# Performance work log

Hardware: AMD Instinct MI355X
Metric: run time of the kernel (lower is better)

The kernel has to match this reference:

```python
import math
import jax, jax.numpy as jnp
from jax import lax

D_MODEL = 1024
BATCH = 8
SEQ = 2048
DEPTH = 4
DEC_BATCH = 128
DEC_SEQ = 8
PAST_LEN = 16384

N_MIXERS = 3
N_LAYERS_A = (DEPTH + 2) // 3
N_LAYERS_B = (DEPTH + 1) // 3
N_LAYERS_C = DEPTH // 3
D_FF = 4 * D_MODEL
CONV_W = 4
NORM_EPS = 1e-6

D_LRU = D_MODEL
LRU_BLOCKS = 8
LRU_BLOCK = D_LRU // LRU_BLOCKS
LRU_C = 8.0

D_SSM = 2 * D_MODEL
SSM_HEADDIM = 64
SSM_HEADS = D_SSM // SSM_HEADDIM
SSM_GROUPS = 8
SSM_HPG = SSM_HEADS // SSM_GROUPS
SSM_STATE = 128
SSM_CONV_DIM = D_SSM + 2 * SSM_GROUPS * SSM_STATE
SSM_IN = D_SSM + SSM_CONV_DIM + SSM_HEADS
SSM_CHUNK = 128
SSM_NORM_EPS = 1e-5

RWKV_HEAD = 64
RWKV_HEADS = D_MODEL // RWKV_HEAD
D_DECAY_LORA = 64
D_AAA_LORA = 64
D_GATE_LORA = 128
GN_EPS = 64e-5


def rmsnorm(x, w):
    xf = x.astype(jnp.float32)
    y = xf * lax.rsqrt(jnp.mean(xf * xf, axis=-1, keepdims=True) + NORM_EPS)
    return (y * w.astype(jnp.float32)).astype(x.dtype)


def causal_conv(x, buf, w, b):
    L = x.shape[1]
    xp = jnp.concatenate([buf.astype(x.dtype), x], axis=1)
    y = b + xp[:, 0:L] * w[0]
    for k in range(1, CONV_W):
        y = y + xp[:, k:k + L] * w[k]
    return y, xp[:, -(CONV_W - 1):]


def _lin_combine(e1, e2):
    a1, b1 = e1
    a2, b2 = e2
    return a1 * a2, a2 * b1 + b2


def rglru_mixer(u, conv_buf, h0, start_pos, w_in, conv_w, conv_b, w_r, b_r, w_i, b_i, lam, w_out):
    bsz, L, _ = u.shape
    f32 = jnp.float32
    xb, gate = jnp.split(u @ w_in, 2, axis=-1)
    xc, new_buf = causal_conv(xb, conv_buf, conv_w, conv_b)
    xblk = xc.reshape(bsz, L, LRU_BLOCKS, LRU_BLOCK)
    r = jax.nn.sigmoid(jnp.einsum("blhi,hij->blhj", xblk, w_r).reshape(bsz, L, D_LRU) + b_r)
    i = jax.nn.sigmoid(jnp.einsum("blhi,hij->blhj", xblk, w_i).reshape(bsz, L, D_LRU) + b_i)
    log_a = -LRU_C * r.astype(f32) * jax.nn.softplus(-lam.astype(f32))
    reset = ((start_pos + jnp.arange(L)) == 0)[None, :, None]
    a = jnp.where(reset, 0.0, jnp.exp(log_a))
    mult = jnp.where(reset, 1.0, jnp.sqrt(-jnp.expm1(2.0 * log_a)))
    bterm = mult * (i * xc).astype(f32)
    bterm = bterm.at[:, 0].add(a[:, 0] * h0.astype(f32))
    _, h = lax.associative_scan(_lin_combine, (a, bterm), axis=1)
    y = (h * jax.nn.gelu(gate.astype(f32))).astype(u.dtype)
    return y @ w_out, new_buf, h[:, -1].astype(h0.dtype)


def ssd_chunked(x, dt, A, B, C, s0):
    f32 = jnp.float32
    bsz, L = x.shape[:2]
    q = SSM_CHUNK if L % SSM_CHUNK == 0 else L
    nc = L // q
    xc = x.reshape(bsz, nc, q, SSM_GROUPS, SSM_HPG, SSM_HEADDIM).astype(f32)
    dtc = dt.reshape(bsz, nc, q, SSM_GROUPS, SSM_HPG).astype(f32)
    Bc = B.reshape(bsz, nc, q, SSM_GROUPS, SSM_STATE).astype(f32)
    Cc = C.reshape(bsz, nc, q, SSM_GROUPS, SSM_STATE).astype(f32)
    acs = jnp.cumsum(dtc * A, axis=2)
    xdt = xc * dtc[..., None]
    seg = acs[:, :, :, None] - acs[:, :, None, :]
    mask = jnp.tril(jnp.ones((q, q), bool))[:, :, None, None]
    Ldec = jnp.exp(jnp.where(mask, seg, -jnp.inf))
    CB = jnp.einsum("bcign,bcjgn->bcijg", Cc, Bc)
    y_diag = jnp.einsum("bcijg,bcijge,bcjgep->bcigep", CB, Ldec, xdt)
    decay_end = jnp.exp(acs[:, :, -1:] - acs)
    st = jnp.einsum("bcjgn,bcjge,bcjgep->bcgepn", Bc, decay_end, xdt)
    chunk_decay = jnp.exp(acs[:, :, -1])

    def step(s, inp):
        dec, st_c = inp
        return s * dec[..., None, None] + st_c, s

    s_fin, s_start = lax.scan(step, s0.astype(f32),
                              (jnp.moveaxis(chunk_decay, 1, 0), jnp.moveaxis(st, 1, 0)))
    s_start = jnp.moveaxis(s_start, 0, 1)
    y_off = jnp.einsum("bcign,bcige,bcgepn->bcigep", Cc, jnp.exp(acs), s_start)
    y = (y_diag + y_off).reshape(bsz, L, SSM_GROUPS, SSM_HPG, SSM_HEADDIM)
    return y, s_fin


def mamba2_mixer(u, conv_buf, ssm0, w_in, conv_w, conv_b, dt_bias, a_log, d_skip, norm_w, w_out):
    bsz, L, _ = u.shape
    f32 = jnp.float32
    z, xbc, dt = jnp.split(u @ w_in, [D_SSM, D_SSM + SSM_CONV_DIM], axis=-1)
    xbc, new_buf = causal_conv(xbc, conv_buf, conv_w, conv_b)
    xbc = jax.nn.silu(xbc)
    xs, Bm, Cm = jnp.split(xbc, [D_SSM, D_SSM + SSM_GROUPS * SSM_STATE], axis=-1)
    xs = xs.reshape(bsz, L, SSM_GROUPS, SSM_HPG, SSM_HEADDIM)
    Bm = Bm.reshape(bsz, L, SSM_GROUPS, SSM_STATE)
    Cm = Cm.reshape(bsz, L, SSM_GROUPS, SSM_STATE)
    dt = jax.nn.softplus(dt.astype(f32) + dt_bias.astype(f32)).reshape(bsz, L, SSM_GROUPS, SSM_HPG)
    A = -jnp.exp(a_log.astype(f32)).reshape(SSM_GROUPS, SSM_HPG)
    s0 = ssm0.reshape(bsz, SSM_GROUPS, SSM_HPG, SSM_HEADDIM, SSM_STATE)
    y, s_fin = ssd_chunked(xs, dt, A, Bm, Cm, s0)
    y = y + d_skip.astype(f32).reshape(SSM_GROUPS, SSM_HPG, 1) * xs.astype(f32)
    yg = (y.reshape(bsz, L, D_SSM) * jax.nn.silu(z.astype(f32))).reshape(bsz, L, SSM_GROUPS, D_SSM // SSM_GROUPS)
    yg = yg * lax.rsqrt(jnp.mean(yg * yg, axis=-1, keepdims=True) + SSM_NORM_EPS)
    yg = (yg.reshape(bsz, L, D_SSM) * norm_w.astype(f32)).astype(u.dtype)
    s_fin = s_fin.reshape(bsz, SSM_HEADS, SSM_HEADDIM, SSM_STATE).astype(ssm0.dtype)
    return yg @ w_out, new_buf, s_fin


def rwkv7_mixer(u, shift0, wkv0, mu, w_rkv, w0, w_w1, w_w2, a0, w_a1, w_a2, w_g1, w_g2,
                k_k, k_a, r_k, lnx_w, lnx_b, w_out):
    bsz, L, _ = u.shape
    f32 = jnp.float32
    prev = jnp.concatenate([shift0[:, None].astype(u.dtype), u[:, :-1]], axis=1)
    xm = u[None] + (prev - u)[None] * mu[:, None, None, :]
    r, k, v = jnp.einsum("sbld,sde->sble", xm[:3], w_rkv)
    xw, xa, xg = xm[3], xm[4], xm[5]
    w_log = -jax.nn.softplus(-(w0 + jnp.tanh(xw @ w_w1) @ w_w2)) - 0.5
    decay = jnp.exp(-jnp.exp(w_log.astype(f32)))
    a = jax.nn.sigmoid(a0 + (xa @ w_a1) @ w_a2)
    g = jax.nn.sigmoid(xg @ w_g1) @ w_g2

    def heads(t):
        return t.reshape(bsz, L, RWKV_HEADS, RWKV_HEAD).astype(f32)

    kk = heads(k * k_k)
    kk = kk / jnp.maximum(jnp.linalg.norm(kk, axis=-1, keepdims=True), 1e-12)
    k = k * (1.0 + (a - 1.0) * k_a)
    r_h, k_h, v_h, a_h, w_h = heads(r), heads(k), heads(v), heads(a), heads(decay)

    def step(S, inp):
        r_t, k_t, v_t, kk_t, a_t, w_t = inp
        sa = jnp.einsum("bhvk,bhk->bhv", S, kk_t)
        S = (S * w_t[:, :, None, :] - sa[..., None] * (kk_t * a_t)[:, :, None, :]
             + v_t[..., None] * k_t[:, :, None, :])
        return S, jnp.einsum("bhvk,bhk->bhv", S, r_t)

    seq = tuple(jnp.moveaxis(t, 1, 0) for t in (r_h, k_h, v_h, kk, a_h, w_h))
    S_fin, o = lax.scan(step, wkv0.astype(f32), seq)
    o = jnp.moveaxis(o, 0, 1)
    mean = jnp.mean(o, axis=-1, keepdims=True)
    var = jnp.mean(jnp.square(o - mean), axis=-1, keepdims=True)
    o = ((o - mean) * lax.rsqrt(var + GN_EPS)).reshape(bsz, L, D_MODEL) * lnx_w + lnx_b
    bonus = (jnp.sum(r_h * k_h * r_k, axis=-1, keepdims=True) * v_h).reshape(bsz, L, D_MODEL)
    out = ((o + bonus) * g).astype(u.dtype)
    return out @ w_out, u[:, -1], S_fin.astype(wkv0.dtype)


def sqrelu_mlp(u, w1, w2):
    return jnp.square(jax.nn.relu(u @ w1)) @ w2


def run_trunk(x, lru_conv, lru_h, ssm_conv, ssm_state, rw_shift, rw_wkv, start_pos, p):
    n_lc, n_lh, n_sc, n_ss, n_rs, n_rw = [], [], [], [], [], []
    ia = ib = ic = 0
    for layer in range(DEPTH):
        u = rmsnorm(x, p["norm_mix"][layer])
        kind = layer % N_MIXERS
        if kind == 0:
            out, cb, h = rglru_mixer(u, lru_conv[ia], lru_h[ia], start_pos,
                                     p["lru_w_in"][ia], p["lru_conv_w"][ia], p["lru_conv_b"][ia],
                                     p["lru_w_r"][ia], p["lru_b_r"][ia], p["lru_w_i"][ia], p["lru_b_i"][ia],
                                     p["lru_lambda"][ia], p["lru_w_out"][ia])
            n_lc.append(cb)
            n_lh.append(h)
            ia += 1
        elif kind == 1:
            out, cb, s = mamba2_mixer(u, ssm_conv[ib], ssm_state[ib],
                                      p["ssm_w_in"][ib], p["ssm_conv_w"][ib], p["ssm_conv_b"][ib],
                                      p["ssm_dt_bias"][ib], p["ssm_a_log"][ib], p["ssm_d"][ib],
                                      p["ssm_norm_w"][ib], p["ssm_w_out"][ib])
            n_sc.append(cb)
            n_ss.append(s)
            ib += 1
        else:
            out, sh, S = rwkv7_mixer(u, rw_shift[ic], rw_wkv[ic],
                                     p["rwkv_mu"][ic], p["rwkv_w_rkv"][ic], p["rwkv_w0"][ic],
                                     p["rwkv_w_w1"][ic], p["rwkv_w_w2"][ic], p["rwkv_a0"][ic],
                                     p["rwkv_w_a1"][ic], p["rwkv_w_a2"][ic], p["rwkv_w_g1"][ic],
                                     p["rwkv_w_g2"][ic], p["rwkv_k_k"][ic], p["rwkv_k_a"][ic],
                                     p["rwkv_r_k"][ic], p["rwkv_lnx_w"][ic], p["rwkv_lnx_b"][ic],
                                     p["rwkv_w_out"][ic])
            n_rs.append(sh)
            n_rw.append(S)
            ic += 1
        x = x + out.astype(x.dtype)
        x = x + sqrelu_mlp(rmsnorm(x, p["norm_ffn"][layer]), p["ffn_w1"][layer], p["ffn_w2"][layer]).astype(x.dtype)
# ... rest of the reference not shown
```

## Files before the change

### kernel.hip

```cpp
#include <hip/hip_runtime.h>
#include <hip/hip_cooperative_groups.h>
#include <stdint.h>
#include <stdio.h>
#include <string.h>
namespace cg = cooperative_groups;

typedef unsigned short bf16_t;
typedef __attribute__((ext_vector_type(8))) short bf16x8;
typedef __attribute__((ext_vector_type(16))) float f32x16;

#define DI __device__ __forceinline__

constexpr int T_ = 17408;
constexpr int TP_ = 16384;
constexpr int NTHR = 256;
constexpr int MT_ = T_ / 128;

enum {
  I_XP = 0, I_XS, I_ST_LC, I_ST_LH, I_ST_SC, I_ST_SS, I_ST_RS, I_ST_RW,
  I_NMIX, I_NFFN, I_NFIN,
  I_LRU_WIN, I_LRU_CW, I_LRU_CB, I_LRU_WR, I_LRU_BR, I_LRU_WI, I_LRU_BI, I_LRU_LAM, I_LRU_WOUT,
  I_SSM_WIN, I_SSM_CW, I_SSM_CB, I_SSM_DTB, I_SSM_ALOG, I_SSM_D, I_SSM_NW, I_SSM_WOUT,
  I_RW_MU, I_RW_WRKV, I_RW_W0, I_RW_WW1, I_RW_WW2, I_RW_A0, I_RW_WA1, I_RW_WA2, I_RW_WG1, I_RW_WG2,
  I_RW_KK, I_RW_KA, I_RW_RK, I_RW_LNW, I_RW_LNB, I_RW_WOUT,
// ... 4 lines not shown
constexpr size_t O_LC_P = O_Y + (size_t)T_ * 1024;
constexpr size_t O_LC_S = O_LC_P + 2 * 8 * 3 * 1024;
constexpr size_t O_LH_P = O_LC_S + 2 * 128 * 3 * 1024;
constexpr size_t O_LH_S = O_LH_P + 2 * 8 * 1024;
constexpr size_t O_SC_P = O_LH_S + 2 * 128 * 1024;
constexpr size_t O_SC_S = O_SC_P + 8 * 3 * 4096;
constexpr size_t O_SS_P = O_SC_S + 128 * 3 * 4096;
constexpr size_t O_SS_S = O_SS_P + (size_t)8 * 32 * 64 * 128;
constexpr size_t O_RS_P = O_SS_S + (size_t)128 * 32 * 64 * 128;
constexpr size_t O_RS_S = O_RS_P + 8 * 1024;
constexpr size_t O_RW_P = O_RS_S + 128 * 1024;
constexpr size_t O_RW_S = O_RW_P + 8 * 16 * 64 * 64;

constexpr size_t W_X = 0;
constexpr size_t W_U = W_X + (size_t)T_ * 1024 * 4;
constexpr size_t W_WT = W_U + (size_t)T_ * 1024 * 2;
constexpr size_t WA_IN = 0;
constexpr size_t WA_G = WA_IN + 2 * 2048 * 1024;
constexpr size_t WA_OUT = WA_G + 2 * 2048 * 128;
constexpr size_t WB_XBC = WA_OUT + 2 * 1024 * 1024;
constexpr size_t WB_Z = WB_XBC + 4128 * 1024;
constexpr size_t WB_OUT = WB_Z + 2048 * 1024;
constexpr size_t WC_RKV = WB_OUT + 1024 * 2048;
constexpr size_t WC_L1 = WC_RKV + 3 * 1024 * 1024;
constexpr size_t WC_W2 = WC_L1 + 256 * 1024;
constexpr size_t WC_A2 = WC_W2 + 1024 * 64;
constexpr size_t WC_G2 = WC_A2 + 1024 * 64;
constexpr size_t WC_OUT = WC_G2 + 1024 * 128;
constexpr size_t WF_1 = WC_OUT + 1024 * 1024;
constexpr size_t WF_2 = WF_1 + (size_t)4 * 4096 * 1024;
constexpr size_t W_WT_ELEMS = WF_2 + (size_t)4 * 4096 * 1024;
constexpr size_t W_S = W_WT + W_WT_ELEMS * 2;
constexpr size_t SZ_TD2 = (size_t)T_ * 1024 * 2;
constexpr size_t SZ_TD4 = (size_t)T_ * 1024 * 4;
constexpr size_t S_HB = W_S;
constexpr size_t SA_XB = W_S;
constexpr size_t SA_GT = SA_XB + SZ_TD2;
constexpr size_t SA_XC = SA_GT + SZ_TD2;
constexpr size_t SA_AA = SA_XC + SZ_TD2;
constexpr size_t SA_BB = SA_AA + SZ_TD4;
constexpr size_t SA_CP = SA_BB + SZ_TD4;
constexpr size_t SA_CS = SA_CP + 8 * 64 * 1024 * 4;
constexpr size_t SB_XBCP = W_S;
constexpr size_t SB_Y = W_S;
constexpr size_t SB_XBC = SB_XBCP + SZ_TD2 * 4;
constexpr size_t SB_DT = SB_XBC + SZ_TD2 * 4;
constexpr size_t SC_UP = W_S;
constexpr size_t SC_O = W_S;
constexpr size_t SC_R = SC_UP + SZ_TD2;
constexpr size_t SC_K = SC_R + SZ_TD2;
constexpr size_t SC_V = SC_K + SZ_TD2;
constexpr size_t SC_LH = SC_V + SZ_TD2;
constexpr size_t SC_WD = SC_LH + (size_t)T_ * 256 * 2;
constexpr size_t SC_AA = SC_WD + SZ_TD4;
constexpr size_t SC_G = SC_AA + SZ_TD2;
constexpr size_t SC_END = SC_G + SZ_TD2;
static_assert(SC_END <= (size_t)536870912, "ws overflow C");
static_assert(SB_DT + (size_t)T_ * 32 * 4 <= (size_t)536870912, "ws overflow B");
static_assert(SA_CS + 8 * 64 * 1024 * 4 <= (size_t)536870912, "ws overflow A");

constexpr int SMEM_BYTES = 80384;
constexpr size_t W_BAR = (size_t)536870912 - 65536;

struct Params {
  const float* in[N_IN];
  float* out;
  char* ws;
  int ph_begin, ph_end;
};

DI float bf2f(bf16_t h) { return __uint_as_float(((unsigned)h) << 16); }
DI bf16_t f2bf(float f) {
  unsigned u = __float_as_uint(f);
  u += 0x7FFFu + ((u >> 16) & 1u);
  return (bf16_t)(u >> 16);
}
DI unsigned pack2(float a, float b) { return (unsigned)f2bf(a) | ((unsigned)f2bf(b) << 16); }
DI void unpack8(const uint4 v, float (&f)[8]) {
  f[0] = __uint_as_float(v.x << 16); f[1] = __uint_as_float(v.x & 0xFFFF0000u);
  f[2] = __uint_as_float(v.y << 16); f[3] = __uint_as_float(v.y & 0xFFFF0000u);
  f[4] = __uint_as_float(v.z << 16); f[5] = __uint_as_float(v.z & 0xFFFF0000u);
  f[6] = __uint_as_float(v.w << 16); f[7] = __uint_as_float(v.w & 0xFFFF0000u);
}
DI uint4 pack8(const float (&f)[8]) {
  return make_uint4(pack2(f[0], f[1]), pack2(f[2], f[3]), pack2(f[4], f[5]), pack2(f[6], f[7]));
}
DI void load8f(const float* p, float (&f)[8]) {
  float4 a = *(const float4*)p, b = *(const float4*)(p + 4);
  f[0] = a.x; f[1] = a.y; f[2] = a.z; f[3] = a.w; f[4] = b.x; f[5] = b.y; f[6] = b.z; f[7] = b.w;
}
DI void store8f(float* p, const float (&f)[8]) {
  *(float4*)p = make_float4(f[0], f[1], f[2], f[3]);
  *(float4*)(p + 4) = make_float4(f[4], f[5], f[6], f[7]);
}
DI float sigmoidf_(float x) { return 1.f / (1.f + __expf(-x)); }
DI float siluf_(float x) { return x / (1.f + __expf(-x)); }
DI float tanhf_(float y) { return 1.f - 2.f / (1.f + __expf(2.f * y)); }
DI float geluf_(float x) { return 0.5f * x * (1.f + tanhf_(0.7978845608028654f * (x + 0.044715f * x * x * x))); }
DI float softplusf_(float x) { return fmaxf(x, 0.f) + log1pf(__expf(-fabsf(x))); }
DI float wave_sum(float v) {
#pragma unroll
  for (int o = 32; o >= 1; o >>= 1) v += __shfl_xor(v, o, 64);
  return v;
}
template <int CTRL> DI float dppf(float x) {
  return __int_as_float(__builtin_amdgcn_update_dpp(0, __float_as_int(x), CTRL, 0xf, 0xf, false));
}
template <int N> DI float red_lanes(float x) {
  x += dppf<0xB1>(x);
  x += dppf<0x4E>(x);
  if (N >= 8) x += dppf<0x141>(x);
  if (N >= 16) x += dppf<0x140>(x);
  return x;
}
DI void tok_info(int t, int& seq, int& l, int& L) {
  if (t < TP_) { seq = t >> 11; l = t & 2047; L = 2048; }
  else { int u = t - TP_; seq = 8 + (u >> 3); l = u & 7; L = 8; }
}
DI int opq(int x) { asm volatile("" : "+v"(x)); return x; }
#define TIDX opq((int)threadIdx.x)
DI f32x16 mfma32(bf16x8 a, bf16x8 b, f32x16 c) { return __builtin_amdgcn_mfma_f32_32x32x16_bf16(a, b, c, 0, 0, 0); }


#define XB_TMO      128
#define XB_XCNT(j)  (256  + 64 * (j))
#define XB_XSUB(j)  (1280 + 64 * (j))
#define XB_XGEN(j)  (2304 + 64 * (j))
#define XB_TOP      3328
#define XB_TOPGEN   3392
#define XCD_BAR_WORDS 3456
#define XB_SPIN_CAP (1u << 22)
#define LAS __attribute__((address_space(3)))
DI unsigned xb_ld(unsigned* p) { return __hip_atomic_load(p, __ATOMIC_RELAXED, __HIP_MEMORY_SCOPE_AGENT); }
DI unsigned xb_add(unsigned* p, unsigned v) { return __hip_atomic_fetch_add(p, v, __ATOMIC_RELAXED, __HIP_MEMORY_SCOPE_AGENT); }
DI unsigned xb_xcc_id() { return (unsigned)__builtin_amdgcn_s_getreg((3 << 11) | 20) & 0xFu; }
#define XB_SPIN(cond, bar) do { unsigned _sp = 0; while (cond) { __builtin_amdgcn_s_sleep(1); \
    if ((++_sp & 255u) == 0u) { if (xb_ld(&(bar)[XB_TMO])) break; if (_sp > XB_SPIN_CAP) { atomicAdd(&(bar)[XB_TMO], 1u); break; } } } } while (0)
struct XcdBarrier { unsigned* bar; unsigned x; volatile LAS unsigned* st; };
DI XcdBarrier xcd_barrier_post(unsigned* bar, volatile LAS unsigned* st) {
  XcdBarrier b; b.bar = bar; b.x = xb_xcc_id(); b.st = st;
  if (threadIdx.x == 0) st[2] = xb_add(&bar[XB_XCNT(b.x)], 1u);
  return b;
}
DI void xcd_barrier_complete(unsigned* bar, unsigned x, unsigned& nloc, unsigned& nx) {
  const unsigned G = gridDim.x * gridDim.y * gridDim.z;
  unsigned sum, cnt, mine, sp = 0u;
  for (;;) {
    sum = 0u; cnt = 0u; mine = 0u;
#pragma unroll
    for (unsigned j = 0; j < 16; ++j) { const unsigned c = xb_ld(&bar[XB_XCNT(j)]); sum += c; cnt += (c > 0u) ? 1u : 0u; mine = (j == x) ? c : mine; }
    if (sum == G) break;
    __builtin_amdgcn_s_sleep(1);
    if ((++sp & 255u) == 0u) { if (xb_ld(&bar[XB_TMO])) break; if (sp > XB_SPIN_CAP) { atomicAdd(&bar[XB_TMO], 1u); break; } }
  }
  nloc = mine > 0u ? mine : 1u; nx = cnt > 0u ? cnt : 1u;
}
DI void xcd_barrier(const XcdBarrier& b) {
  asm volatile("s_waitcnt vmcnt(0)" ::: "memory");
  __syncthreads();
  if (threadIdx.x == 0) {
    unsigned* bar = b.bar;
    __builtin_amdgcn_s_waitcnt(0);
    unsigned nloc = b.st[0], nx = b.st[1];
    if (nloc == 0u) { xcd_barrier_complete(bar, b.x, nloc, nx); b.st[0] = nloc; b.st[1] = nx; }
    const unsigned old = xb_add(&bar[XB_XSUB(b.x)], 1u);
    const unsigned gen = old / nloc;
// ... 477 lines not shown
      X[i] = (i < np) ? xp[i] : xs[i - np];
  }
  float* tile = (float*)smem;
  int toff = 0;
  for (int jn = 0; jn < N_TJOBS; ++jn) {
    const TJob tj = get_tjob(p, jn);
    const int nkt = tj.K >> 6, nnt = (tj.N + 63) >> 6;
    const int ntiles = nkt * nnt;
    const int start = (((int)blockIdx.x - (toff % G)) + G) % G;
    for (int t = start; t < ntiles; t += G) {
      const int kt = t / nnt, nt = t - kt * nnt;
      const int k0 = kt * 64, n0 = nt * 64;
      __syncthreads();
#pragma unroll 4
      for (int i = 0; i < 16; ++i) {
        const int k = i * 4 + (tid >> 6), n = tid & 63;
        float v = 0.f;
        if (n0 + n < tj.N) v = tj.src[(size_t)(k0 + k) * tj.src_ld + n0 + n];
        tile[k * 65 + n] = v;
      }
      __syncthreads();
      const int n = tid >> 2, kq = tid & 3;
      if (n0 + n < tj.N) {
        int nrow = n0 + n;
        if (tj.kind) {
          const int ch = tj.n_off + n0 + n;
          nrow = (ch >> 6) * 128 + ((ch >> 5) & 1) * 64 + (tj.kind - 1) * 32 + (ch & 31);
        }
        float f[8], g[8];
#pragma unroll
        for (int e = 0; e < 8; ++e) { f[e] = tile[(kq * 16 + e) * 65 + n]; g[e] = tile[(kq * 16 + 8 + e) * 65 + n]; }
        uint4* d = (uint4*)(tj.dst + (size_t)nrow * tj.K + k0 + kq * 16);
        d[0] = pack8(f); d[1] = pack8(g);
      }
    }
    toff += ntiles;
  }
}

DI void ph_rmsnorm(const Params& p, int mode, const float* w) {
  const int tid_ = TIDX; const int lane = tid_ & 63;
  const int gw = blockIdx.x * 4 + (tid_ >> 6), nw = gridDim.x * 4;
  const float* X = (const float*)(p.ws + W_X);
  bf16_t* U = (bf16_t*)(p.ws + W_U);
  bf16_t* UP = (bf16_t*)(p.ws + SC_UP);
  float4 wv[4];
#pragma unroll
  for (int i = 0; i < 4; ++i) wv[i] = ((const float4*)w)[lane + 64 * i];
  for (int row = gw; row < T_; row += nw) {
    const float4* xr = (const float4*)(X + (size_t)row * 1024);
    float4 v[4]; float ss = 0.f;
#pragma unroll
    for (int i = 0; i < 4; ++i) { v[i] = xr[lane + 64 * i]; ss += v[i].x * v[i].x + v[i].y * v[i].y + v[i].z * v[i].z + v[i].w * v[i].w; }
    ss = wave_sum(ss);
    const float rstd = rsqrtf(ss * (1.f / 1024.f) + 1e-6f);
    int seq, l, L; tok_info(row, seq, l, L);
#pragma unroll
    for (int i = 0; i < 4; ++i) {
      const int c = 4 * (lane + 64 * i);
      float4 y = make_float4(v[i].x * rstd * wv[i].x, v[i].y * rstd * wv[i].y, v[i].z * rstd * wv[i].z, v[i].w * rstd * wv[i].w);
      if (mode == 2) {
        *(float4*)(p.out + O_Y + (size_t)row * 1024 + c) = y;
      } else {
        uint2 pk = make_uint2(pack2(y.x, y.y), pack2(y.z, y.w));
        *(uint2*)(U + (size_t)row * 1024 + c) = pk;
        if (mode == 1) {
          if (l + 1 < L) *(uint2*)(UP + (size_t)(row + 1) * 1024 + c) = pk;
          if (l == 0) {
            uint2 pz = make_uint2(0, 0);
            if (seq >= 8) { float4 s = *(const float4*)(p.in[I_ST_RS] + (size_t)(seq - 8) * 1024 + c); pz = make_uint2(pack2(s.x, s.y), pack2(s.z, s.w)); }
            *(uint2*)(UP + (size_t)row * 1024 + c) = pz;
          }
          if (l == L - 1) {
            float* o = (seq < 8) ? (p.out + O_RS_P + (size_t)seq * 1024 + c) : (p.out + O_RS_S + (size_t)(seq - 8) * 1024 + c);
            *(float4*)o = y;
          }
        }
      }
    }
  }
}

template <int C, bool SILU>
DI void ph_conv(const bf16_t* src, bf16_t* dst, const float* cw, const float* cb, const float* state,
                float* out_p, float* out_s) {
  constexpr int GR = C / 8;
  const size_t total = (size_t)T_ * GR;
  for (size_t idx = (size_t)blockIdx.x * NTHR + TIDX; idx < total; idx += (size_t)gridDim.x * NTHR) {
    const int t = (int)(idx / GR), c = (int)(idx % GR) * 8;
    int seq, l, L; tok_info(t, seq, l, L);
    float acc[8]; load8f(cb + c, acc);
    float xcur[8];
#pragma unroll
    for (int jj = 0; jj < 4; ++jj) {
      const int ls = l - 3 + jj;
      float xv[8];
      if (ls >= 0) { unpack8(*(const uint4*)(src + (size_t)(t - 3 + jj) * C + c), xv); }
      else if (seq >= 8) { load8f(state + ((size_t)(seq - 8) * 3 + (ls + 3)) * C + c, xv); }
      else {
#pragma unroll
        for (int e = 0; e < 8; ++e) xv[e] = 0.f;
      }
      float w8[8]; load8f(cw + (size_t)jj * C + c, w8);
#pragma unroll
      for (int e = 0; e < 8; ++e) acc[e] += w8[e] * xv[e];
      if (jj == 3) {
#pragma unroll
        for (int e = 0; e < 8; ++e) xcur[e] = xv[e];
      }
    }
    if (SILU) {
#pragma unroll
      for (int e = 0; e < 8; ++e) acc[e] = siluf_(acc[e]);
    }
    *(uint4*)(dst + (size_t)t * C + c) = pack8(acc);
    if (l >= L - 3) {
      const int r = l - (L - 3);
      float* o = (seq < 8) ? (out_p + ((size_t)seq * 3 + r) * C + c) : (out_s + ((size_t)(seq - 8) * 3 + r) * C + c);
      store8f(o, xcur);
    }
  }
}

DI void ph_lru_scan1(const Params& p) {
  const float* AA = (const float*)(p.ws + SA_AA);
  const float* BB = (const float*)(p.ws + SA_BB);
  float* CP = (float*)(p.ws + SA_CP);
  float* CS = (float*)(p.ws + SA_CS);
  const int total = 8 * 64 * 1024;
  for (int idx = blockIdx.x * NTHR + TIDX; idx < total; idx += gridDim.x * NTHR) {
    const int ch = idx & 1023, c = (idx >> 10) & 63, b = idx >> 16;
    const size_t base = ((size_t)b * 2048 + c * 32) * 1024 + ch;
    float P = 1.f, S = 0.f;
#pragma unroll 8
    for (int s = 0; s < 32; ++s) {
      const float a = AA[base + (size_t)s * 1024], bb = BB[base + (size_t)s * 1024];
      S = a * S + bb; P *= a;
    }
    CP[idx] = P; CS[idx] = S;
  }
}
DI void ph_lru_scan2(const Params& p, int ia) {
  const float* AA = (const float*)(p.ws + SA_AA);
  const float* BB = (const float*)(p.ws + SA_BB);
  const float* CP = (const float*)(p.ws + SA_CP);
  const float* CS = (const float*)(p.ws + SA_CS);
  bf16_t* GT = (bf16_t*)(p.ws + SA_GT);
  const int nP = 8 * 64 * 1024, total = nP + 128 * 1024;
  for (int idx = blockIdx.x * NTHR + TIDX; idx < total; idx += gridDim.x * NTHR) {
    if (idx < nP) {
      const int ch = idx & 1023, c = (idx >> 10) & 63, b = idx >> 16;
      float h = 0.f;
      for (int c2 = 0; c2 < c; ++c2) {
        const int ci = ((b * 64 + c2) << 10) + ch;
        h = CP[ci] * h + CS[ci];
      }
      const size_t base = ((size_t)b * 2048 + c * 32) * 1024 + ch;
#pragma unroll 8
      for (int s = 0; s < 32; ++s) {
        const size_t o = base + (size_t)s * 1024;
        h = AA[o] * h + BB[o];
        GT[o] = f2bf(h * bf2f(GT[o]));
      }
      if (c == 63) p.out[O_LH_P + ((size_t)ia * 8 + b) * 1024 + ch] = h;
    } else {
      const int u = idx - nP; const int ch = u & 1023, s = u >> 10;
      float h = p.in[I_ST_LH][((size_t)ia * 128 + s) * 1024 + ch];
      const size_t base = ((size_t)TP_ + s * 8) * 1024 + ch;
#pragma unroll
      for (int q = 0; q < 8; ++q) {
        const size_t o = base + (size_t)q * 1024;
        h = AA[o] * h + BB[o];
        GT[o] = f2bf(h * bf2f(GT[o]));
      }
      p.out[O_LH_S + ((size_t)ia * 128 + s) * 1024 + ch] = h;
    }
  }
}

DI void ssd_item(const Params& p, char* smem, int seq, int h) {
  const int tid = TIDX, lane = tid & 63, w = tid >> 6, r32 = lane & 31, hh = lane >> 5;
  bf16_t* Cs = (bf16_t*)smem;
  bf16_t* Bs = Cs + 64 * 136;
  bf16_t* Sb = Bs + 64 * 136;
  bf16_t* Xt = Sb + 64 * 136;
  bf16_t* Btr = Xt + 64 * 72;
  float* dts = (float*)(Btr + 128 * 72);
  float* acs = dts + 64;
  bf16_t* Ws = Bs;
  const bf16_t* XBC = (const bf16_t*)(p.ws + SB_XBC);
  const float* DT = (const float*)(p.ws + SB_DT);
  bf16_t* Y = (bf16_t*)(p.ws + SB_Y);
  const bool prompt = seq < 8;
  const int nchunk = prompt ? 32 : 1, Lv = prompt ? 64 : 8;
  const int tbase = prompt ? seq * 2048 : TP_ + (seq - 8) * 8;
  const int g = h >> 2;
  const float Ah = -__expf(p.in[I_SSM_ALOG][h]);
  const float Dh = p.in[I_SSM_D][h];
  f32x16 accS[2];
  {
    const float* s0 = p.in[I_ST_SS] + ((size_t)(seq - 8) * 32 + h) * 64 * 128;
#pragma unroll
    for (int mi = 0; mi < 2; ++mi)
#pragma unroll
      for (int r = 0; r < 16; ++r) {
        const int prow = mi * 32 + (r & 3) + 8 * (r >> 2) + 4 * hh, n = 32 * w + r32;
        accS[mi][r] = prompt ? 0.f : s0[(size_t)prow * 128 + n];
      }
  }
  __syncthreads();
#pragma unroll
  for (int mi = 0; mi < 2; ++mi)
#pragma unroll
    for (int r = 0; r < 16; ++r) {
      const int prow = mi * 32 + (r & 3) + 8 * (r >> 2) + 4 * hh, n = 32 * w + r32;
      Sb[prow * 136 + n] = f2bf(accS[mi][r]);
    }
  for (int c = 0; c < nchunk; ++c) {
    const int t0 = tbase + c * 64;
    __syncthreads();
    if (tid < 64) {
      const float dtv = (tid < Lv) ? DT[(size_t)(t0 + tid) * 32 + h] : 0.f;
      float x = dtv * Ah;
#pragma unroll
      for (int o = 1; o < 64; o <<= 1) { const float y = __shfl_up(x, o, 64); if (lane >= o) x += y; }
      dts[tid] = dtv; acs[tid] = x;
    }
    __syncthreads();
    const float aend = acs[63];
#pragma unroll
    for (int i = 0; i < 4; ++i) {
      const int id = tid + 256 * i, row = id >> 4, ch = id & 15;
      uint4 cv = make_uint4(0, 0, 0, 0), bv = make_uint4(0, 0, 0, 0);
      if (row < Lv) {
        const bf16_t* src = XBC + (size_t)(t0 + row) * 4096 + g * 128 + ch * 8;
        bv = *(const uint4*)(src + 2048);
        cv = *(const uint4*)(src + 3072);
      }
      *(uint4*)(Cs + row * 136 + ch * 8) = cv;
      *(uint4*)(Bs + row * 136 + ch * 8) = bv;
      float f[8]; unpack8(bv, f);
      const float sc = __expf(aend - acs[row]);
#pragma unroll
      for (int e = 0; e < 8; ++e) Btr[(ch * 8 + e) * 72 + row] = f2bf(f[e] * sc);
    }
// ... 31 lines not shown
      }
    }
    __syncthreads();
    {
      const int pt = w & 1;
      f32x16 yd, yo;
#pragma unroll
      for (int r = 0; r < 16; ++r) { yd[r] = 0.f; yo[r] = 0.f; }
#pragma unroll
      for (int ks = 0; ks < 4; ++ks) {
        bf16x8 a = *(const bf16x8*)(Ws + (it * 32 + r32) * 72 + ks * 16 + hh * 8);
        bf16x8 b = *(const bf16x8*)(Xt + (pt * 32 + r32) * 72 + ks * 16 + hh * 8);
        yd = mfma32(a, b, yd);
      }
#pragma unroll
      for (int ks = 0; ks < 8; ++ks) {
        bf16x8 a = *(const bf16x8*)(Cs + (it * 32 + r32) * 136 + ks * 16 + hh * 8);
        bf16x8 b = *(const bf16x8*)(Sb + (pt * 32 + r32) * 136 + ks * 16 + hh * 8);
        yo = mfma32(a, b, yo);
      }
      const int pp = pt * 32 + r32;
#pragma unroll
      for (int r = 0; r < 16; ++r) {
        const int ii = it * 32 + (r & 3) + 8 * (r >> 2) + 4 * hh;
        if (ii < Lv) {
          const size_t t = (size_t)(t0 + ii);
          const float xv = bf2f(XBC[t * 4096 + h * 64 + pp]);
          const float yv = yd[r] + __expf(acs[ii]) * yo[r] + Dh * xv;
          Y[t * 2048 + h * 64 + pp] = f2bf(yv);
        }
      }
    }
    {
      const float dec = __expf(aend);
#pragma unroll
      for (int mi = 0; mi < 2; ++mi)
#pragma unroll
        for (int r = 0; r < 16; ++r) accS[mi][r] *= dec;
#pragma unroll
      for (int ks = 0; ks < 4; ++ks) {
        bf16x8 b = *(const bf16x8*)(Btr + (32 * w + r32) * 72 + ks * 16 + hh * 8);
        bf16x8 a0 = *(const bf16x8*)(Xt + (r32) * 72 + ks * 16 + hh * 8);
        bf16x8 a1 = *(const bf16x8*)(Xt + (32 + r32) * 72 + ks * 16 + hh * 8);
        accS[0] = mfma32(a0, b, accS[0]);
        accS[1] = mfma32(a1, b, accS[1]);
      }
    }
    __syncthreads();
#pragma unroll
    for (int mi = 0; mi < 2; ++mi)
#pragma unroll
      for (int r = 0; r < 16; ++r) {
        const int prow = mi * 32 + (r & 3) + 8 * (r >> 2) + 4 * hh, n = 32 * w + r32;
        Sb[prow * 136 + n] = f2bf(accS[mi][r]);
      }
  }
  float* dst = prompt ? (p.out + O_SS_P + ((size_t)seq * 32 + h) * 64 * 128)
                      : (p.out + O_SS_S + ((size_t)(seq - 8) * 32 + h) * 64 * 128);
#pragma unroll
  for (int mi = 0; mi < 2; ++mi)
#pragma unroll
    for (int r = 0; r < 16; ++r) {
      const int prow = mi * 32 + (r & 3) + 8 * (r >> 2) + 4 * hh, n = 32 * w + r32;
      dst[(size_t)prow * 128 + n] = accS[mi][r];
    }
}

DI void ph_ssd(const Params& p, char* smem) {
  const int G = gridDim.x, bid = blockIdx.x;
  int it = bid, step = G;
  if (G >= 512) { if (bid < 256) { step = 1 << 30; } else { step = G - 256; } }
#pragma nounroll
  for (; it < 256 + 4096; it += step) {
    const int seq = (it < 256) ? (it >> 5) : (8 + ((it - 256) >> 5));
    ssd_item(p, smem, seq, it & 31);
  }
}

DI void ph_gnorm(const Params& p) {
  const int tid_ = TIDX; const int lane = tid_ & 63;
  const int gw = blockIdx.x * 4 + (tid_ >> 6), nw = gridDim.x * 4;
  bf16_t* Y = (bf16_t*)(p.ws + SB_Y);
  const float* nwt = p.in[I_SSM_NW];
  for (int item = gw; item < T_ * 8; item += nw) {
    const int t = item >> 3, g = item & 7;
    bf16_t* yp = Y + (size_t)t * 2048 + g * 256 + lane * 4;
    const uint2 v = *(const uint2*)yp;
    const float f0 = __uint_as_float(v.x << 16), f1 = __uint_as_float(v.x & 0xFFFF0000u);
    const float f2 = __uint_as_float(v.y << 16), f3 = __uint_as_float(v.y & 0xFFFF0000u);
    const float ss = wave_sum(f0 * f0 + f1 * f1 + f2 * f2 + f3 * f3);
    const float rstd = rsqrtf(ss * (1.f / 256.f) + 1e-5f);
    const float4 wv = *(const float4*)(nwt + g * 256 + lane * 4);
    *(uint2*)yp = make_uint2(pack2(f0 * rstd * wv.x, f1 * rstd * wv.y), pack2(f2 * rstd * wv.z, f3 * rstd * wv.w));
  }
}

template <int LPR>
DI void wkv_item(const Params& p, char* smem, int seq, int head, int part) {
  constexpr int ROWS = 256 / LPR, KPL = 64 / LPR;
  const int tid = TIDX;
  float* sR = (float*)smem;
  float* sK = sR + 2048;
  float* sKK = sK + 2048;
  float* sBB = sKK + 2048;
  float* sW = sBB + 2048;
  float* sV = sW + 2048;
  float* sO = sV + 2048;
  const bf16_t* R = (const bf16_t*)(p.ws + SC_R);
  const bf16_t* K = (const bf16_t*)(p.ws + SC_K);
  const bf16_t* V = (const bf16_t*)(p.ws + SC_V);
  const bf16_t* AAc = (const bf16_t*)(p.ws + SC_AA);
  const float* WD = (const float*)(p.ws + SC_WD);
  bf16_t* O = (bf16_t*)(p.ws + SC_O);
  const bool prompt = seq < 8;
  const int nch = prompt ? 64 : 1, nvalid = prompt ? 32 : 8;
  const int tbase = prompt ? seq * 2048 : TP_ + (seq - 8) * 8;
  const int row_l = tid / LPR, q = tid % LPR, row = part * ROWS + row_l;
  float S[KPL];
  {
    const float* s0 = p.in[I_ST_RW] + (((size_t)(seq - 8) * 16 + head) * 64 + row) * 64 + q * KPL;
#pragma unroll
    for (int e = 0; e < KPL; ++e) S[e] = prompt ? 0.f : s0[e];
  }
  const int pst = tid >> 3, pk0 = (tid & 7) * 8, pcol = head * 64 + pk0;
  float kk8[8], ka8[8];
  load8f(p.in[I_RW_KK] + pcol, kk8);
  load8f(p.in[I_RW_KA] + pcol, ka8);
  for (int c = 0; c < nch; ++c) {
    const int t0 = tbase + c * 32;
    __syncthreads();
    if (pst < nvalid) {
      const size_t o = (size_t)(t0 + pst) * 1024 + pcol;
      float r8[8], k8[8], v8[8], a8[8], w8[8];
      unpack8(*(const uint4*)(R + o), r8);
      unpack8(*(const uint4*)(K + o), k8);
      unpack8(*(const uint4*)(V + o), v8);
      unpack8(*(const uint4*)(AAc + o), a8);
      load8f(WD + o, w8);
      float kr[8], ss = 0.f;
#pragma unroll
      for (int e = 0; e < 8; ++e) { kr[e] = k8[e] * kk8[e]; ss += kr[e] * kr[e]; }
      ss = red_lanes<8>(ss);
      const float inv = 1.f / fmaxf(sqrtf(ss), 1e-12f);
      float kp[8], bb[8];
#pragma unroll
      for (int e = 0; e < 8; ++e) { kr[e] *= inv; kp[e] = k8[e] * (1.f + (a8[e] - 1.f) * ka8[e]); bb[e] = kr[e] * a8[e]; }
      const int lo = pst * 64 + pk0;
      store8f(sR + lo, r8); store8f(sK + lo, kp); store8f(sKK + lo, kr); store8f(sBB + lo, bb);
      store8f(sW + lo, w8); store8f(sV + lo, v8);
    }
    __syncthreads();
    for (int st = 0; st < nvalid; ++st) {
      const int lo = st * 64 + q * KPL;
      float kk[KPL], ww[KPL], bb[KPL], kp[KPL], rr[KPL];
#pragma unroll
      for (int e = 0; e < KPL; e += 4) {
        const float4 a = *(const float4*)(sKK + lo + e); kk[e] = a.x; kk[e + 1] = a.y; kk[e + 2] = a.z; kk[e + 3] = a.w;
        const float4 b = *(const float4*)(sW + lo + e); ww[e] = b.x; ww[e + 1] = b.y; ww[e + 2] = b.z; ww[e + 3] = b.w;
        const float4 d = *(const float4*)(sBB + lo + e); bb[e] = d.x; bb[e + 1] = d.y; bb[e + 2] = d.z; bb[e + 3] = d.w;
        const float4 f = *(const float4*)(sK + lo + e); kp[e] = f.x; kp[e + 1] = f.y; kp[e + 2] = f.z; kp[e + 3] = f.w;
        const float4 g = *(const float4*)(sR + lo + e); rr[e] = g.x; rr[e + 1] = g.y; rr[e + 2] = g.z; rr[e + 3] = g.w;
      }
      const float vv = sV[st * 64 + row];
      float sa = 0.f;
#pragma unroll
      for (int e = 0; e < KPL; ++e) sa += S[e] * kk[e];
      sa = red_lanes<LPR>(sa);
      float oo = 0.f;
#pragma unroll
      for (int e = 0; e < KPL; ++e) {
        S[e] = S[e] * ww[e] - sa * bb[e] + vv * kp[e];
        oo += S[e] * rr[e];
      }
      oo = red_lanes<LPR>(oo);
      if (q == 0) sO[st * ROWS + row_l] = oo;
    }
    __syncthreads();
    for (int i = tid; i < nvalid * ROWS; i += NTHR) {
      const int st = i / ROWS, rr = i % ROWS;
      O[(size_t)(t0 + st) * 1024 + head * 64 + part * ROWS + rr] = f2bf(sO[i]);
    }
  }
  float* dst = prompt ? (p.out + O_RW_P + (((size_t)seq * 16 + head) * 64 + row) * 64 + q * KPL)
                      : (p.out + O_RW_S + (((size_t)(seq - 8) * 16 + head) * 64 + row) * 64 + q * KPL);
#pragma unroll
  for (int e = 0; e < KPL; ++e) dst[e] = S[e];
}

template <int LPR>
DI void ph_wkv(const Params& p, char* smem) {
  constexpr int NPART = 64 / (256 / LPR);
  const int G = gridDim.x, bid = blockIdx.x;
  const int nP = 128 * NPART, nS = 2048 * NPART;
  for (int it = bid; it < nP + nS; it += G) {
    int seq, head, part;
    if (it < nP) { part = it % NPART; const int sh = it / NPART; seq = sh >> 4; head = sh & 15; }
    else { const int u = it - nP; part = u % NPART; const int sh = u / NPART; seq = 8 + (sh >> 4); head = sh & 15; }
    wkv_item<LPR>(p, smem, seq, head, part);
  }
}

DI void ph_wkv_post(const Params& p) {
  const int tid_ = TIDX; const int lane = tid_ & 63;
  const int gw = blockIdx.x * 4 + (tid_ >> 6), nw = gridDim.x * 4;
  const bf16_t* R = (const bf16_t*)(p.ws + SC_R);
  const bf16_t* K = (const bf16_t*)(p.ws + SC_K);
  const bf16_t* V = (const bf16_t*)(p.ws + SC_V);
  const bf16_t* AAc = (const bf16_t*)(p.ws + SC_AA);
  const bf16_t* Gg = (const bf16_t*)(p.ws + SC_G);
  const bf16_t* O = (const bf16_t*)(p.ws + SC_O);
  bf16_t* U = (bf16_t*)(p.ws + W_U);
  for (int item = gw; item < T_ * 16; item += nw) {
    const int t = item >> 4, head = item & 15, col = head * 64 + lane;
    const size_t o = (size_t)t * 1024 + col;
    const float ov = bf2f(O[o]);
    const float mean = wave_sum(ov) * (1.f / 64.f);
    const float d = ov - mean;
    const float var = wave_sum(d * d) * (1.f / 64.f);
    const float on = d * rsqrtf(var + 64e-5f) * p.in[I_RW_LNW][col] + p.in[I_RW_LNB][col];
    const float r = bf2f(R[o]), k = bf2f(K[o]), a = bf2f(AAc[o]), v = bf2f(V[o]);
    const float kp = k * (1.f + (a - 1.f) * p.in[I_RW_KA][col]);
    const float s = wave_sum(r * kp * p.in[I_RW_RK][col]);
    U[o] = f2bf((on + s * v) * bf2f(Gg[o]));
  }
}

constexpr int NPH = 40;
#ifndef REP_GEMM
#define REP_GEMM 1
#endif
#ifndef REP_SSD
#define REP_SSD 1
#endif
#ifndef REP_WKV
#define REP_WKV 1
#endif
#ifndef REP_MISC
#define REP_MISC 1
#endif

__global__ void __launch_bounds__(NTHR, 2) mega(Params p) {
  __shared__ __attribute__((aligned(16))) char smem[SMEM_BYTES];
  __shared__ uint4 xb_words;
  cg::grid_group grid = cg::this_grid();
  if (threadIdx.x == 0) xb_words = make_uint4(0u, 0u, 0u, 0u);
  __syncthreads();
  XcdBarrier xb = xcd_barrier_post((unsigned*)(p.ws + W_BAR), (volatile LAS unsigned*)&xb_words);
  int ph = 0;
#define PH(...)                                                     \
  {                                                                 \
    if (ph >= p.ph_begin && ph < p.ph_end) {                        \
      __VA_ARGS__;                                                  \
      xcd_barrier(xb);                                              \
    }                                                               \
    ++ph;                                                           \
  }
#define PHR(rep, ...)                                               \
  {                                                                 \
    if (ph >= p.ph_begin && ph < p.ph_end) {                        \
      for (int rep_ = 0; rep_ < (rep); ++rep_) {                    \
        __VA_ARGS__;                                                \
        xcd_barrier(xb);                                            \
      }                                                             \
    }                                                               \
    ++ph;                                                           \
  }
#define PH_LAST(...)                                                \
  {                                                                 \
    if (ph >= p.ph_begin && ph < p.ph_end) { __VA_ARGS__; }         \
    ++ph;                                                           \
  }
  bf16_t* wt = (bf16_t*)(p.ws + W_WT);
  bf16_t* U = (bf16_t*)(p.ws + W_U);
  float* X = (float*)(p.ws + W_X);

  {
    if (ph >= p.ph_begin && ph < p.ph_end) { ph_prologue(p, smem); grid.sync(); }
    ++ph;
    if (threadIdx.x == 0) {
      unsigned* bar = (unsigned*)(p.ws + W_BAR);
      unsigned base = 0;
      for (unsigned jx = 0; jx < 16; ++jx) { const unsigned c = xb_ld(&bar[XB_XCNT(jx)]); base += (jx < xb.x) ? c : 0u; }
      volatile LAS unsigned* st = (volatile LAS unsigned*)&xb_words;
      st[3] = base + st[2];
    }
    __syncthreads();
  }

#pragma nounroll
  for (int layer = 0; layer < 4; ++layer) {
    const int kind = layer % 3;
    PHR(REP_MISC, ph_rmsnorm(p, kind == 2 ? 1 : 0, p.in[I_NMIX] + layer * 1024));
    if (kind == 0) {
      const int ia = layer / 3;
      PHR(REP_GEMM, {
        GJob j = mkjob(U, 1024, wt + WA_IN + (size_t)ia * 2048 * 1024, 1024, 1024, 2048);
        j.o0 = p.ws + SA_XB; j.o1 = p.ws + SA_GT;
        int toff = 0; gemm_run<EPI_LRU_IN, false>(j, 8, toff, smem, VBLOCK());
      });
      PHR(REP_MISC, (ph_conv<1024, false>((const bf16_t*)(p.ws + SA_XB), (bf16_t*)(p.ws + SA_XC),
                               p.in[I_LRU_CW] + (size_t)ia * 4 * 1024, p.in[I_LRU_CB] + (size_t)ia * 1024,
                               p.in[I_ST_LC] + (size_t)ia * 128 * 3 * 1024,
                               p.out + O_LC_P + (size_t)ia * 8 * 3 * 1024, p.out + O_LC_S + (size_t)ia * 128 * 3 * 1024)));
      PHR(REP_GEMM, {
        const int G = gridDim.x;
        for (int tile = VBLOCK(); tile < MT_ * 8; tile += G) {
          const int mt = tile >> 3, jt = tile & 7;
          GJob j = mkjob((const bf16_t*)(p.ws + SA_XC) + jt * 128, 1024,
                         wt + WA_G + (size_t)ia * 2048 * 128, 128, 128, 2048);
          j.o0 = p.ws + SA_AA; j.o1 = p.ws + SA_XC;
          j.x0 = p.in[I_LRU_BR] + ia * 1024; j.x1 = p.in[I_LRU_BI] + ia * 1024; j.x2 = p.in[I_LRU_LAM] + ia * 1024;
          gemm_tile_dma<EPI_GATES>(j, mt * 128, jt * 256, 0, 4, smem);
        }
      });
      PHR(REP_MISC, ph_lru_scan1(p));
      PH(ph_lru_scan2(p, ia));
      PH({
        GJob j = mkjob((const bf16_t*)(p.ws + SA_GT), 1024, wt + WA_OUT + (size_t)ia * 1024 * 1024, 1024, 1024, 1024);
        j.o0 = X;
        gemm_streamk<EPI_RESID>(j, 4, smem, VBLOCK(), (unsigned*)(p.ws + W_BAR) + 4096, (unsigned)(layer * 2 + 1));
      });
    } else if (kind == 1) {
      PHR(REP_GEMM, {
        GJob j = mkjob(U, 1024, wt + WB_XBC, 1024, 1024, 4128);
        j.o0 = p.ws + SB_XBCP; j.o1 = p.ws + SB_DT; j.x0 = p.in[I_SSM_DTB];
        int toff = 0; gemm_run<EPI_SSM_XBC, false>(j, 17, toff, smem, VBLOCK());
      });
      PHR(REP_MISC, (ph_conv<4096, true>((const bf16_t*)(p.ws + SB_XBCP), (bf16_t*)(p.ws + SB_XBC),
                              p.in[I_SSM_CW], p.in[I_SSM_CB], p.in[I_ST_SC],
                              p.out + O_SC_P, p.out + O_SC_S)));
      PHR(REP_SSD, ph_ssd(p, smem));
      PH({
        GJob j = mkjob(U, 1024, wt + WB_Z, 1024, 1024, 2048);
        j.o0 = p.ws + SB_Y;
        int toff = 0; gemm_run<EPI_SSM_Z, false>(j, 8, toff, smem, VBLOCK());
      });
      PH(ph_gnorm(p));
      PH({
        GJob j = mkjob((const bf16_t*)(p.ws + SB_Y), 2048, wt + WB_OUT, 2048, 2048, 1024);
        j.o0 = X;
        gemm_streamk<EPI_RESID>(j, 4, smem, VBLOCK(), (unsigned*)(p.ws + W_BAR) + 4096, (unsigned)(layer * 2 + 1));
      });
    } else {
      PHR(REP_GEMM, {
        int toff = 0;
        for (int s = 0; s < 3; ++s) {
          GJob j = mkjob(U, 1024, wt + WC_RKV + (size_t)s * 1024 * 1024, 1024, 1024, 1024);
          j.A2 = (const bf16_t*)(p.ws + SC_UP); j.mu = p.in[I_RW_MU] + s * 1024;
          j.o0 = p.ws + SC_R + (size_t)s * SZ_TD2; j.ldo = 1024; j.act = 0;
          gemm_run<EPI_ST, true>(j, 8, toff, smem, VBLOCK());
        }
        for (int s = 0; s < 3; ++s) {
          const int nv = (s == 2) ? 128 : 64;
          GJob j = mkjob(U, 1024, wt + WC_L1 + (size_t)s * 64 * 1024, 1024, 1024, nv);
          j.A2 = (const bf16_t*)(p.ws + SC_UP); j.mu = p.in[I_RW_MU] + (3 + s) * 1024;
          j.o0 = p.ws + SC_LH + (size_t)s * 64 * 2; j.ldo = 256; j.act = (s == 0) ? 1 : (s == 2 ? 2 : 0);
          gemm_run<EPI_ST, true>(j, 1, toff, smem, VBLOCK());
        }
      });
      PHR(REP_GEMM, {
        int toff = 0;
        const bf16_t* LH = (const bf16_t*)(p.ws + SC_LH);
        {
          GJob j = mkjob(LH, 256, wt + WC_W2, 64, 64, 1024);
          j.o0 = p.ws + SC_WD; j.x0 = p.in[I_RW_W0];
          gemm_run<EPI_DECAY, false>(j, 4, toff, smem, VBLOCK());
        }
        {
          GJob j = mkjob(LH + 64, 256, wt + WC_A2, 64, 64, 1024);
          j.o0 = p.ws + SC_AA; j.x0 = p.in[I_RW_A0];
          gemm_run<EPI_SIGB, false>(j, 4, toff, smem, VBLOCK());
        }
        {
          GJob j = mkjob(LH + 128, 256, wt + WC_G2, 128, 128, 1024);
          j.o0 = p.ws + SC_G; j.ldo = 1024; j.act = 0;
          gemm_run<EPI_ST, false>(j, 4, toff, smem, VBLOCK());
        }
      });
      PHR(REP_WKV, ph_wkv<8>(p, smem));
      PHR(REP_MISC, ph_wkv_post(p));
      PH({
        GJob j = mkjob(U, 1024, wt + WC_OUT, 1024, 1024, 1024);
        j.o0 = X;
        gemm_streamk<EPI_RESID>(j, 4, smem, VBLOCK(), (unsigned*)(p.ws + W_BAR) + 4096, (unsigned)(layer * 2 + 1));
      });
    }
    PHR(REP_MISC, ph_rmsnorm(p, 0, p.in[I_NFFN] + layer * 1024));
    PHR(REP_GEMM, {
      GJob j = mkjob(U, 1024, wt + WF_1 + (size_t)layer * 4096 * 1024, 1024, 1024, 4096);
      j.o0 = p.ws + S_HB;
      int toff = 0; gemm_run<EPI_FFN1, false>(j, 16, toff, smem, VBLOCK());
    });
    PH({
      GJob j = mkjob((const bf16_t*)(p.ws + S_HB), 4096, wt + WF_2 + (size_t)layer * 4096 * 1024, 4096, 4096, 1024);
      j.o0 = X;
      gemm_streamk<EPI_RESID>(j, 4, smem, VBLOCK(), (unsigned*)(p.ws + W_BAR) + 4096, (unsigned)(layer * 2 + 2));
    });
  }
  PH_LAST(ph_rmsnorm(p, 2, p.in[I_NFIN]));
#undef PH
#undef PH_LAST
}

extern "C" void kernel_launch(void* const* d_in, const int* in_sizes, int n_in, void* d_out, int out_size,
                              void* d_ws, size_t ws_size, hipStream_t stream) {
  Params p;
  memset(&p, 0, sizeof(p));
  for (int i = 0; i < N_IN; ++i) p.in[i] = (const float*)d_in[i];
  p.out = (float*)d_out;
  p.ws = (char*)d_ws;
  p.ph_begin = 0;
  p.ph_end = 1000;
  static int grid_blocks = 0;
  if (!grid_blocks) {
    int dev = 0, cus = 0, per_cu = 0;
    hipGetDevice(&dev);
    hipDeviceGetAttribute(&cus, hipDeviceAttributeMultiprocessorCount, dev);
    hipOccupancyMaxActiveBlocksPerMultiprocessor(&per_cu, mega, NTHR, 0);
    if (per_cu > 2) per_cu = 2;
    if (per_cu < 1) per_cu = 1;
    grid_blocks = cus * per_cu;
  }
  if (ws_size < (size_t)536870912) fprintf(stderr, "workspace too small: %zu\n", ws_size);
  (void)hipMemsetAsync((char*)d_ws + W_BAR, 0, (4096 + 1024) * 4, stream);
  void* args[] = {&p};
  hipError_t e = hipLaunchCooperativeKernel((void*)mega, dim3(grid_blocks), dim3(NTHR), args, 0, stream);
  if (e != hipSuccess) fprintf(stderr, "cooperative launch failed: %s (grid %d)\n", hipGetErrorString(e), grid_blocks);
}
```

Measured before the change: 6.963 ms.

## Vectorize elementwise phases, prefetch LRU scan loads, and widen WKV lanes-per-row

Several memory-bound phases are reworked: the LRU chunk scans load all 32 AA/BB/GT values into registers before the recurrence, the group norm processes two items per iteration, and the WKV post-processing handles four columns per lane with 16-lane reductions instead of one column per lane with full-wave reductions. The conv phase gains restrict qualifiers and unroll 2, and the WKV scan template switches from 8 to 16 lanes per row. These changes aim to raise memory-level parallelism and cut per-element reduction and loop overhead. The cost is higher register pressure, which may lower occupancy in the cooperative megakernel.

```diff
diff --git a/kernel.hip b/kernel.hip
--- a/kernel.hip
+++ b/kernel.hip
@@ -110,6 +110,10 @@
   f[4] = __uint_as_float(v.z << 16); f[5] = __uint_as_float(v.z & 0xFFFF0000u);
   f[6] = __uint_as_float(v.w << 16); f[7] = __uint_as_float(v.w & 0xFFFF0000u);
 }
+DI void unpack4(const uint2 v, float (&f)[4]) {
+  f[0] = __uint_as_float(v.x << 16); f[1] = __uint_as_float(v.x & 0xFFFF0000u);
+  f[2] = __uint_as_float(v.y << 16); f[3] = __uint_as_float(v.y & 0xFFFF0000u);
+}
 DI uint4 pack8(const float (&f)[8]) {
   return make_uint4(pack2(f[0], f[1]), pack2(f[2], f[3]), pack2(f[4], f[5]), pack2(f[6], f[7]));
 }
@@ -753,10 +757,12 @@
 }
 
 template <int C, bool SILU>
-DI void ph_conv(const bf16_t* src, bf16_t* dst, const float* cw, const float* cb, const float* state,
-                float* out_p, float* out_s) {
+DI void ph_conv(const bf16_t* __restrict__ src, bf16_t* __restrict__ dst, const float* __restrict__ cw,
+                const float* __restrict__ cb, const float* __restrict__ state,
+                float* __restrict__ out_p, float* __restrict__ out_s) {
   constexpr int GR = C / 8;
   const size_t total = (size_t)T_ * GR;
+#pragma unroll 2
   for (size_t idx = (size_t)blockIdx.x * NTHR + TIDX; idx < total; idx += (size_t)gridDim.x * NTHR) {
     const int t = (int)(idx / GR), c = (int)(idx % GR) * 8;
     int seq, l, L; tok_info(t, seq, l, L);
@@ -803,11 +809,11 @@
     const int ch = idx & 1023, c = (idx >> 10) & 63, b = idx >> 16;
     const size_t base = ((size_t)b * 2048 + c * 32) * 1024 + ch;
     float P = 1.f, S = 0.f;
-#pragma unroll 8
-    for (int s = 0; s < 32; ++s) {
-      const float a = AA[base + (size_t)s * 1024], bb = BB[base + (size_t)s * 1024];
-      S = a * S + bb; P *= a;
-    }
+    float av[32], bv[32];
+#pragma unroll
+    for (int s = 0; s < 32; ++s) { av[s] = AA[base + (size_t)s * 1024]; bv[s] = BB[base + (size_t)s * 1024]; }
+#pragma unroll
+    for (int s = 0; s < 32; ++s) { S = av[s] * S + bv[s]; P *= av[s]; }
     CP[idx] = P; CS[idx] = S;
   }
 }
@@ -821,17 +827,21 @@
   for (int idx = blockIdx.x * NTHR + TIDX; idx < total; idx += gridDim.x * NTHR) {
     if (idx < nP) {
       const int ch = idx & 1023, c = (idx >> 10) & 63, b = idx >> 16;
+      const size_t base = ((size_t)b * 2048 + c * 32) * 1024 + ch;
+      float av[32], bv[32]; bf16_t gv[32];
+#pragma unroll
+      for (int s = 0; s < 32; ++s) { const size_t o = base + (size_t)s * 1024; av[s] = AA[o]; bv[s] = BB[o]; gv[s] = GT[o]; }
       float h = 0.f;
+#pragma unroll 8
       for (int c2 = 0; c2 < c; ++c2) {
         const int ci = ((b * 64 + c2) << 10) + ch;
         h = CP[ci] * h + CS[ci];
       }
-      const size_t base = ((size_t)b * 2048 + c * 32) * 1024 + ch;
-#pragma unroll 8
+#pragma unroll
       for (int s = 0; s < 32; ++s) {
         const size_t o = base + (size_t)s * 1024;
-        h = AA[o] * h + BB[o];
-        GT[o] = f2bf(h * bf2f(GT[o]));
+        h = av[s] * h + bv[s];
+        GT[o] = f2bf(h * bf2f(gv[s]));
       }
       if (c == 63) p.out[O_LH_P + ((size_t)ia * 8 + b) * 1024 + ch] = h;
     } else {
@@ -1029,16 +1039,19 @@
   const int gw = blockIdx.x * 4 + (tid_ >> 6), nw = gridDim.x * 4;
   bf16_t* Y = (bf16_t*)(p.ws + SB_Y);
   const float* nwt = p.in[I_SSM_NW];
-  for (int item = gw; item < T_ * 8; item += nw) {
-    const int t = item >> 3, g = item & 7;
-    bf16_t* yp = Y + (size_t)t * 2048 + g * 256 + lane * 4;
-    const uint2 v = *(const uint2*)yp;
-    const float f0 = __uint_as_float(v.x << 16), f1 = __uint_as_float(v.x & 0xFFFF0000u);
-    const float f2 = __uint_as_float(v.y << 16), f3 = __uint_as_float(v.y & 0xFFFF0000u);
-    const float ss = wave_sum(f0 * f0 + f1 * f1 + f2 * f2 + f3 * f3);
-    const float rstd = rsqrtf(ss * (1.f / 256.f) + 1e-5f);
-    const float4 wv = *(const float4*)(nwt + g * 256 + lane * 4);
-    *(uint2*)yp = make_uint2(pack2(f0 * rstd * wv.x, f1 * rstd * wv.y), pack2(f2 * rstd * wv.z, f3 * rstd * wv.w));
+  for (int item = gw; item < T_ * 8; item += 2 * nw) {
+    const int item2 = item + nw; const bool v2 = item2 < T_ * 8;
+    bf16_t* yp1 = Y + (size_t)(item >> 3) * 2048 + (item & 7) * 256 + lane * 4;
+    bf16_t* yp2 = Y + (size_t)((v2 ? item2 : item) >> 3) * 2048 + ((v2 ? item2 : item) & 7) * 256 + lane * 4;
+    const uint2 a = *(const uint2*)yp1; const uint2 b = *(const uint2*)yp2;
+    float f[4], g[4]; unpack4(a, f); unpack4(b, g);
+    const float ss1 = wave_sum(f[0] * f[0] + f[1] * f[1] + f[2] * f[2] + f[3] * f[3]);
+    const float ss2 = wave_sum(g[0] * g[0] + g[1] * g[1] + g[2] * g[2] + g[3] * g[3]);
+    const float r1 = rsqrtf(ss1 * (1.f / 256.f) + 1e-5f), r2 = rsqrtf(ss2 * (1.f / 256.f) + 1e-5f);
+    const float4 w1 = *(const float4*)(nwt + (item & 7) * 256 + lane * 4);
+    const float4 w2 = *(const float4*)(nwt + ((v2 ? item2 : item) & 7) * 256 + lane * 4);
+    *(uint2*)yp1 = make_uint2(pack2(f[0] * r1 * w1.x, f[1] * r1 * w1.y), pack2(f[2] * r1 * w1.z, f[3] * r1 * w1.w));
+    if (v2) *(uint2*)yp2 = make_uint2(pack2(g[0] * r2 * w2.x, g[1] * r2 * w2.y), pack2(g[2] * r2 * w2.z, g[3] * r2 * w2.w));
   }
 }
 
@@ -1150,25 +1163,38 @@
 DI void ph_wkv_post(const Params& p) {
   const int tid_ = TIDX; const int lane = tid_ & 63;
   const int gw = blockIdx.x * 4 + (tid_ >> 6), nw = gridDim.x * 4;
-  const bf16_t* R = (const bf16_t*)(p.ws + SC_R);
-  const bf16_t* K = (const bf16_t*)(p.ws + SC_K);
-  const bf16_t* V = (const bf16_t*)(p.ws + SC_V);
-  const bf16_t* AAc = (const bf16_t*)(p.ws + SC_AA);
-  const bf16_t* Gg = (const bf16_t*)(p.ws + SC_G);
-  const bf16_t* O = (const bf16_t*)(p.ws + SC_O);
-  bf16_t* U = (bf16_t*)(p.ws + W_U);
-  for (int item = gw; item < T_ * 16; item += nw) {
-    const int t = item >> 4, head = item & 15, col = head * 64 + lane;
+  const bf16_t* __restrict__ R = (const bf16_t*)(p.ws + SC_R);
+  const bf16_t* __restrict__ K = (const bf16_t*)(p.ws + SC_K);
+  const bf16_t* __restrict__ V = (const bf16_t*)(p.ws + SC_V);
+  const bf16_t* __restrict__ AAc = (const bf16_t*)(p.ws + SC_AA);
+  const bf16_t* __restrict__ Gg = (const bf16_t*)(p.ws + SC_G);
+  const bf16_t* __restrict__ O = (const bf16_t*)(p.ws + SC_O);
+  bf16_t* __restrict__ U = (bf16_t*)(p.ws + W_U);
+#pragma unroll 2
+  for (int item = gw; item < T_ * 4; item += nw) {
+    const int t = item >> 2, col = (item & 3) * 256 + lane * 4;
     const size_t o = (size_t)t * 1024 + col;
-    const float ov = bf2f(O[o]);
-    const float mean = wave_sum(ov) * (1.f / 64.f);
-    const float d = ov - mean;
-    const float var = wave_sum(d * d) * (1.f / 64.f);
-    const float on = d * rsqrtf(var + 64e-5f) * p.in[I_RW_LNW][col] + p.in[I_RW_LNB][col];
-    const float r = bf2f(R[o]), k = bf2f(K[o]), a = bf2f(AAc[o]), v = bf2f(V[o]);
-    const float kp = k * (1.f + (a - 1.f) * p.in[I_RW_KA][col]);
-    const float s = wave_sum(r * kp * p.in[I_RW_RK][col]);
-    U[o] = f2bf((on + s * v) * bf2f(Gg[o]));
+    float ov[4], rv[4], kv[4], av[4], vv[4], gv[4];
+    unpack4(*(const uint2*)(O + o), ov); unpack4(*(const uint2*)(R + o), rv); unpack4(*(const uint2*)(K + o), kv);
+    unpack4(*(const uint2*)(AAc + o), av); unpack4(*(const uint2*)(V + o), vv); unpack4(*(const uint2*)(Gg + o), gv);
+    const float4 lw = *(const float4*)(p.in[I_RW_LNW] + col), lb = *(const float4*)(p.in[I_RW_LNB] + col);
+    const float4 ka = *(const float4*)(p.in[I_RW_KA] + col), rk = *(const float4*)(p.in[I_RW_RK] + col);
+    const float lwv[4] = {lw.x, lw.y, lw.z, lw.w}, lbv[4] = {lb.x, lb.y, lb.z, lb.w};
+    const float kav[4] = {ka.x, ka.y, ka.z, ka.w}, rkv[4] = {rk.x, rk.y, rk.z, rk.w};
+    const float mean = red_lanes<16>(ov[0] + ov[1] + ov[2] + ov[3]) * (1.f / 64.f);
+    float d[4], s2 = 0.f, s3 = 0.f;
+#pragma unroll
+    for (int e = 0; e < 4; ++e) {
+      d[e] = ov[e] - mean; s2 += d[e] * d[e];
+      const float kp = kv[e] * (1.f + (av[e] - 1.f) * kav[e]);
+      s3 += rv[e] * kp * rkv[e];
+    }
+    s2 = red_lanes<16>(s2); s3 = red_lanes<16>(s3);
+    const float rs = rsqrtf(s2 * (1.f / 64.f) + 64e-5f);
+    float y[4];
+#pragma unroll
+    for (int e = 0; e < 4; ++e) y[e] = (d[e] * rs * lwv[e] + lbv[e] + s3 * vv[e]) * gv[e];
+    *(uint2*)(U + o) = make_uint2(pack2(y[0], y[1]), pack2(y[2], y[3]));
   }
 }
 
@@ -1324,7 +1350,7 @@
           gemm_run<EPI_ST, false>(j, 4, toff, smem, VBLOCK());
         }
       });
-      PHR(REP_WKV, ph_wkv<8>(p, smem));
+      PHR(REP_WKV, ph_wkv<16>(p, smem));
       PHR(REP_MISC, ph_wkv_post(p));
       PH({
         GJob j = mkjob(U, 1024, wt + WC_OUT, 1024, 1024, 1024);
```

Result: faster. 6.368 ms (-8.5%).
